# Performance work log

Measured on AMD Instinct MI355X. Metric: run time of the kernel, lower is better.

The kernel has to match this reference:

```python
import jax, jax.numpy as jnp
from jax import lax

D_MODEL = 1024
BATCH = 4
SEQ = 4096
DEPTH = 2

N_AB_LAYERS = (DEPTH + 1) // 2
N_C_LAYERS = DEPTH // 2

RG_WIDTH = D_MODEL
RG_BLOCKS = 8
RG_BLOCK_DIM = RG_WIDTH // RG_BLOCKS
RG_CONV = 4
RG_C = 8.0

HG_WIDTH = D_MODEL
HG_HEAD_DIM = 128
HG_HEADS = HG_WIDTH // HG_HEAD_DIM
HG_CHUNK = 64

AB_IN_WIDTH = 2 * RG_WIDTH + 4 * HG_WIDTH
AB_MIX_WIDTH = RG_WIDTH + HG_WIDTH
AB_SPLITS = [RG_WIDTH, 2 * RG_WIDTH, 2 * RG_WIDTH + HG_WIDTH,
             2 * RG_WIDTH + 2 * HG_WIDTH, 2 * RG_WIDTH + 3 * HG_WIDTH]

RW_WIDTH = 2 * D_MODEL
RW_HEAD_DIM = 64
RW_HEADS = RW_WIDTH // RW_HEAD_DIM
RW_LORA = 64

RMS_EPS = 1e-6
GN_EPS = 64e-5


def rms_norm(x, g):
    x32 = x.astype(jnp.float32)
    y = x32 * lax.rsqrt(jnp.mean(x32 * x32, axis=-1, keepdims=True) + RMS_EPS)
    return (y * g.astype(jnp.float32)).astype(x.dtype)


def causal_depthwise_conv(x, w, b):
    c = x.shape[-1]
    y = lax.conv_general_dilated(
        x, w.astype(x.dtype)[:, None, :], window_strides=(1,),
        padding=[(RG_CONV - 1, 0)], dimension_numbers=("NWC", "WIO", "NWC"),
        feature_group_count=c)
    return y + b.astype(x.dtype)


def rg_lru(x, w_a, b_a, w_x, b_x, lam):
    bsz, s, _ = x.shape
    xb = x.reshape(bsz, s, RG_BLOCKS, RG_BLOCK_DIM)
    gate_r = jax.nn.sigmoid(jnp.einsum("bsnc,ncd->bsnd", xb, w_a).reshape(bsz, s, RG_WIDTH) + b_a)
    gate_i = jax.nn.sigmoid(jnp.einsum("bsnc,ncd->bsnd", xb, w_x).reshape(bsz, s, RG_WIDTH) + b_x)
    log_a = -RG_C * gate_r * jax.nn.softplus(-lam)
    a = jnp.exp(log_a)
    mult = jnp.sqrt(-jnp.expm1(2.0 * log_a))
    u = mult * (gate_i * x)

    def combine(left, right):
        return (left[0] * right[0], right[0] * left[1] + right[1])

    _, h = lax.associative_scan(combine, (a, u), axis=1)
    return h


def hgrn2_mix(q, f_pre, v, lb):
    bsz, s, _ = q.shape
    n = s // HG_CHUNK
    log_f = jnp.log(lb + (1.0 - lb) * jax.nn.sigmoid(f_pre))
    k = (1.0 - lb) * jax.nn.sigmoid(-f_pre)

    def to_chunks(t):
        return t.reshape(bsz, n, HG_CHUNK, HG_HEADS, HG_HEAD_DIM).transpose(0, 3, 1, 2, 4)

    q, k, v, log_f = to_chunks(q), to_chunks(k), to_chunks(v), to_chunks(log_f)
    cum = jnp.cumsum(log_f, axis=3)
    total = cum[:, :, :, -1:, :]
    q_dec = q * jnp.exp(cum)
    k_inv = k * jnp.exp(-cum)
    k_end = k * jnp.exp(total - cum)
    causal = jnp.tril(jnp.ones((HG_CHUNK, HG_CHUNK), dtype=bool))
    scores = jnp.where(causal, jnp.einsum("bhnld,bhnmd->bhnlm", q_dec, k_inv), 0.0)
    o_intra = jnp.einsum("bhnlm,bhnme->bhnle", scores, v)

    def step(state, inp):
        q_c, k_c, v_c, dec_c = inp
        o_c = jnp.einsum("bhld,bhde->bhle", q_c, state)
        state = state * dec_c[..., None] + jnp.einsum("bhld,bhle->bhde", k_c, v_c)
        return state, o_c

    xs = (jnp.moveaxis(q_dec, 2, 0), jnp.moveaxis(k_end, 2, 0), jnp.moveaxis(v, 2, 0),
          jnp.moveaxis(jnp.exp(total[:, :, :, 0, :]), 2, 0))
    state0 = jnp.zeros((bsz, HG_HEADS, HG_HEAD_DIM, HG_HEAD_DIM), jnp.float32)
    _, o_inter = lax.scan(step, state0, xs)
    o = o_intra + jnp.moveaxis(o_inter, 0, 2)
    return o.transpose(0, 2, 3, 1, 4).reshape(bsz, s, HG_HEADS, HG_HEAD_DIM)


def rglru_hgrn2_layer(h, norm_g, w_in, conv_w, conv_b, w_a, b_a, w_x, b_x, lam, lb, hg_g, w_out):
    bsz, s, _ = h.shape
    u = rms_norm(h, norm_g).astype(jnp.float32)
    z = u @ w_in
    xa, ga, q, f_pre, iv, gb = jnp.split(z, AB_SPLITS, axis=-1)
    xa = causal_depthwise_conv(xa, conv_w, conv_b)
    ya = rg_lru(xa, w_a, b_a, w_x, b_x, lam) * jax.nn.silu(ga)
    o = hgrn2_mix(q, f_pre, iv, lb)
    o = o * lax.rsqrt(jnp.mean(o * o, axis=-1, keepdims=True) + RMS_EPS) * hg_g
    yb = o.reshape(bsz, s, HG_WIDTH) * jax.nn.silu(gb)
    out = jnp.concatenate([ya, yb], axis=-1) @ w_out
    return h + out.astype(h.dtype)


def rwkv7_scan(r, decay, k, v, kk, a):
    bsz = r.shape[0]

    def step(state, inp):
        r_t, w_t, k_t, v_t, kk_t, a_t = inp
        s_kk = jnp.einsum("bhvk,bhk->bhv", state, kk_t)
        state = (state * w_t[:, :, None, :]
                 - s_kk[..., None] * (kk_t * a_t)[:, :, None, :]
                 + v_t[..., None] * k_t[:, :, None, :])
        y_t = jnp.einsum("bhvk,bhk->bhv", state, r_t)
        return state, y_t

    xs = tuple(jnp.moveaxis(t, 1, 0) for t in (r, decay, k, v, kk, a))
    state0 = jnp.zeros((bsz, RW_HEADS, RW_HEAD_DIM, RW_HEAD_DIM), jnp.float32)
    _, y = lax.scan(step, state0, xs)
    return jnp.moveaxis(y, 0, 1)


def rwkv7_layer(h, norm_g, mu, w_r, w_k, w_v, w_g, w0, w1, w2, a0, a1, a2,
                k_k, k_a, r_k, lnx_g, lnx_b, w_o):
    bsz, s, _ = h.shape
    u = rms_norm(h, norm_g).astype(jnp.float32)
    delta = jnp.pad(u, ((0, 0), (1, 0), (0, 0)))[:, :-1] - u
    mu = mu.astype(jnp.float32)
    x_r, x_w, x_k, x_v, x_a, x_g = (u + delta * mu[i] for i in range(6))

    def heads(t):
        return t.reshape(bsz, s, RW_HEADS, RW_HEAD_DIM)

    r = x_r @ w_r
    k_raw = x_k @ w_k
    v = x_v @ w_v
    gate = jax.nn.silu(x_g @ w_g)
    w_log = -jax.nn.softplus(-(w0 + jnp.tanh(x_w @ w1) @ w2)) - 0.5
    decay = jnp.exp(-jnp.exp(w_log))
    a = jax.nn.sigmoid(a0 + (x_a @ a1) @ a2)
    kk = heads(k_raw * k_k)
    kk = kk / jnp.maximum(jnp.sqrt(jnp.sum(kk * kk, axis=-1, keepdims=True)), 1e-12)
    k = heads(k_raw * (1.0 + (a - 1.0) * k_a))
    r, v, decay, a = heads(r), heads(v), heads(decay), heads(a)
    y = rwkv7_scan(r, decay, k, v, kk, a)
    mean = jnp.mean(y, axis=-1, keepdims=True)
    var = jnp.mean(jnp.square(y - mean), axis=-1, keepdims=True)
    y = ((y - mean) * lax.rsqrt(var + GN_EPS)).reshape(bsz, s, RW_WIDTH) * lnx_g + lnx_b
    bonus = (jnp.sum(r * k * r_k, axis=-1, keepdims=True) * v).reshape(bsz, s, RW_WIDTH)
    out = ((y + bonus) * gate) @ w_o
    return h + out.astype(h.dtype)


def setup_inputs(seed: int = 0) -> dict:
    key = jax.random.key(seed)
    ks = iter(jax.random.split(key, 40))
    f32 = jnp.float32

    def nrm(shape, scale):
        return jax.random.normal(next(ks), shape, f32) * scale

    x = nrm((BATCH, SEQ, D_MODEL), 1.0)
    ab_norm_g = 1.0 + nrm((N_AB_LAYERS, D_MODEL), 0.02)
    ab_w_in = nrm((N_AB_LAYERS, D_MODEL, AB_IN_WIDTH), D_MODEL ** -0.5)
    rg_conv_w = nrm((N_AB_LAYERS, RG_CONV, RG_WIDTH), RG_CONV ** -0.5)
    rg_conv_b = nrm((N_AB_LAYERS, RG_WIDTH), 0.02)
    rg_w_a = nrm((N_AB_LAYERS, RG_BLOCKS, RG_BLOCK_DIM, RG_BLOCK_DIM), RG_BLOCK_DIM ** -0.5)
    rg_b_a = nrm((N_AB_LAYERS, RG_WIDTH), 0.02)
    rg_w_x = nrm((N_AB_LAYERS, RG_BLOCKS, RG_BLOCK_DIM, RG_BLOCK_DIM), RG_BLOCK_DIM ** -0.5)
    rg_b_x = nrm((N_AB_LAYERS, RG_WIDTH), 0.02)
    a_pow = jax.random.uniform(next(ks), (N_AB_LAYERS, RG_WIDTH), f32, minval=0.9, maxval=0.999)
    p = a_pow ** (1.0 / RG_C)
    rg_lambda = jnp.log(p) - jnp.log1p(-p)
    hg_lb_logits = nrm((N_AB_LAYERS + 1, HG_WIDTH), 0.1)
    hg_norm_g = 1.0 + nrm((N_AB_LAYERS, HG_HEAD_DIM), 0.02)
    ab_w_out = nrm((N_AB_LAYERS, AB_MIX_WIDTH, D_MODEL), AB_MIX_WIDTH ** -0.5)

    c_norm_g = 1.0 + nrm((N_C_LAYERS, D_MODEL), 0.02)
    c_mu = jax.random.uniform(next(ks), (N_C_LAYERS, 6, D_MODEL), f32)
    c_w_r = nrm((N_C_LAYERS, D_MODEL, RW_WIDTH), D_MODEL ** -0.5)
    c_w_k = nrm((N_C_LAYERS, D_MODEL, RW_WIDTH), D_MODEL ** -0.5)
    c_w_v = nrm((N_C_LAYERS, D_MODEL, RW_WIDTH), D_MODEL ** -0.5)
    c_w_g = nrm((N_C_LAYERS, D_MODEL, RW_WIDTH), D_MODEL ** -0.5)
    c_w0 = jnp.linspace(-6.0, -1.0, RW_WIDTH, dtype=f32)[None, :] + nrm((N_C_LAYERS, RW_WIDTH), 0.1)
    c_w1 = nrm((N_C_LAYERS, D_MODEL, RW_LORA), D_MODEL ** -0.5)
    c_w2 = nrm((N_C_LAYERS, RW_LORA, RW_WIDTH), 0.5 * RW_LORA ** -0.5)
    c_a0 = nrm((N_C_LAYERS, RW_WIDTH), 0.1)
    c_a1 = nrm((N_C_LAYERS, D_MODEL, RW_LORA), D_MODEL ** -0.5)
    c_a2 = nrm((N_C_LAYERS, RW_LORA, RW_WIDTH), RW_LORA ** -0.5)
    c_k_k = 0.85 + nrm((N_C_LAYERS, RW_WIDTH), 0.02)
    c_k_a = 1.0 + nrm((N_C_LAYERS, RW_WIDTH), 0.02)
    c_r_k = nrm((N_C_LAYERS, RW_HEADS, RW_HEAD_DIM), 0.1)
    c_lnx_g = 1.0 + nrm((N_C_LAYERS, RW_WIDTH), 0.02)
    c_lnx_b = nrm((N_C_LAYERS, RW_WIDTH), 0.02)
    c_w_o = nrm((N_C_LAYERS, RW_WIDTH, D_MODEL), RW_WIDTH ** -0.5)
    final_g = 1.0 + nrm((D_MODEL,), 0.02)
    return {
        "x": x, "ab_norm_g": ab_norm_g, "ab_w_in": ab_w_in, "rg_conv_w": rg_conv_w,
        "rg_conv_b": rg_conv_b, "rg_w_a": rg_w_a, "rg_b_a": rg_b_a, "rg_w_x": rg_w_x,
# ... rest of the reference not shown
```

## Files before the change

### kernel.hip

```cpp
#define PROBE 0
#include <hip/hip_runtime.h>
#include <hip/hip_cooperative_groups.h>
#include <cstdio>
#include <cstring>
#include <cstdint>
namespace cg = cooperative_groups;
namespace pg8 {
#define PG8_LAS __attribute__((address_space(3)))
typedef unsigned short bf16_t;
typedef short bf16x8 __attribute__((ext_vector_type(8)));
typedef float f32x4 __attribute__((ext_vector_type(4)));
typedef unsigned u32x4 __attribute__((ext_vector_type(4)));
constexpr int BM = 256, BK = 64, HALF = 128, HTB = HALF * BK * 2  , STAGE_BYTES = 8 * HTB, NXCD = 8, WGM = 8;

__host__ __device__ __forceinline__ int lds_byte(int r, int c) { const int st = (r >> 4) * 2 + (c >> 5), rr = r & 15, cc = c & 31, ob = rr * 64 + cc * 2; return st * 1024 + (ob ^ (((ob >> 9) & 1) << 5)); }
__host__ __device__ __forceinline__ void stage_rc(int b, int& R, int& C) { const int st = b / 1024, sb = b % 1024, swz = sb ^ (((sb >> 9) & 1) << 5); R = (st >> 1) * 16 + swz / 64; C = (st & 1) * 32 + (swz % 64) / 2; }
__host__ __device__ __forceinline__ int perm32(int rho) { const int n = rho >> 4, i = rho & 15; return 8 * (i >> 2) + 4 * n + (i & 3); }

struct Unit { int pm, pn; };
struct Gemm { const bf16_t* A; const bf16_t* Bt; int M, N, K, lda; };

struct StaticOrder {
    int nM, nN, nwg, G, c;
    __host__ __device__ void init(int M, int N, int G_, int c_) { nM = M / BM; nN = N / BM; nwg = nM * nN; G = G_; c = c_; }
// ... 210 lines not shown
            PG8_WAIT_V(6); PG8_BAR; PG8_MMA(1, 1, At, B1); PG8_BAR;
            }
        }
        if constexpr (ALIGN_EPI) { if (wr == 0) PG8_BAR; }
        if constexpr (!Epi::AFTER_DRAIN) { E(acc, cur, wr, wc, fr, fq); S.done(cur); }
        if (!has_next) break;
#pragma unroll
        for (int a = 0; a < 2; ++a)
#pragma unroll
            for (int b = 0; b < 2; ++b)
#pragma unroll
                for (int m = 0; m < 4; ++m)
#pragma unroll
                    for (int n = 0; n < 2; ++n) acc[a][b][m][n] = (f32x4){0.f, 0.f, 0.f, 0.f};
        cur = nxt; cA = nA; cB = nB; ++ui;
        if constexpr (ALIGN_EPI) { if (wr == 1) PG8_BAR; }
    }
    PG8_WAIT_V(0);
    if constexpr (!ALIGN_EPI) { if (wr == 0) PG8_BAR; }
    PG8_BAR;
    if constexpr (Epi::AFTER_DRAIN) { E.fused(acc, cur, wr, wc, fr, fq, lds, wid, lane); S.done(cur); }
#undef PG8_SA
#undef PG8_SB
#undef PG8_STAGE
#undef PG8_LDA
#undef PG8_LDB
#undef PG8_MMA
#undef PG8_WAIT_V
#undef PG8_WAIT_L
#undef PG8_BAR
#undef PG8_SCHED
}
}
#define GAS __attribute__((address_space(1)))
#define LAS __attribute__((address_space(3)))
typedef unsigned short bf16_t;
typedef short bf16x8 __attribute__((ext_vector_type(8)));
typedef float f32x4 __attribute__((ext_vector_type(4)));
typedef unsigned u32x4 __attribute__((ext_vector_type(4)));
typedef unsigned u32x2 __attribute__((ext_vector_type(2)));
typedef float f32x2 __attribute__((ext_vector_type(2)));
constexpr int NT = 512, PROWS6 = 8192;
constexpr int T = 16384, SEQ = 4096, D = 1024, ZW = 6144;
constexpr size_t MiB = 1u << 20;
constexpr size_t WS_DEC = 0;
constexpr size_t WS_Z = 4 * MiB;
constexpr size_t WS_WIN = 196 * MiB, WS_WOUT = 208 * MiB, WS_RGA = 212 * MiB, WS_RGX = 212 * MiB + 256 * 1024;
constexpr size_t WS_OI = 213 * MiB;
constexpr size_t WS_A2 = 4 * MiB;
constexpr size_t WS_R = 68 * MiB;
constexpr size_t WS_V = 132 * MiB;
constexpr size_t WS_WC = 196 * MiB, WS_WO = 229 * MiB, WS_LW = 233 * MiB, WS_LA = 235 * MiB;
constexpr size_t WS_W2T = 237 * MiB, WS_A2T = 237 * MiB + 256 * 1024, WS_GR = 238 * MiB, WS_ST = 239 * MiB, WS_XG = 241 * MiB;
constexpr size_t WS_BAR = 2 * MiB;
constexpr int LDS_BYTES = 147456, LDS_MISC = 147456 - 64;

struct Params { const GAS float* in[32]; GAS float* out; GAS unsigned char* ws; long long dry; };
#ifndef PROBE
#define PROBE 0
#endif
enum { I_X = 0, I_ABG, I_WIN, I_CONVW, I_CONVB, I_RGWA, I_RGBA, I_RGWX, I_RGBX, I_LAM, I_LB, I_HGG, I_WOUT, I_CNG, I_MU, I_WR, I_WK, I_WV, I_WG, I_W0, I_W1, I_W2, I_A0, I_A1, I_A2, I_KK, I_KA, I_RK, I_LNG, I_LNB, I_WO, I_FG };

__device__ __forceinline__ unsigned f2bf(float f) { unsigned u = __float_as_uint(f); return (u + 0x7fffu + ((u >> 16) & 1u)) >> 16; }
__device__ __forceinline__ float bf2f(unsigned h) { return __uint_as_float(h << 16); }
__device__ __forceinline__ unsigned pk2(float lo, float hi) { return f2bf(lo) | (f2bf(hi) << 16); }
__device__ __forceinline__ float sigmf(float x) { return __builtin_amdgcn_rcpf(1.0f + __expf(-x)); }
__device__ __forceinline__ float wave_sum(float v) {
#pragma unroll
    for (int o = 1; o < 64; o <<= 1) v += __shfl_xor(v, o);
    return v;
}
#define OPQ_TID unsigned char* WSP = launder_ws(((unsigned char*)p.ws)); int tid = threadIdx.x; asm volatile("" : "+v"(tid)); const int lane = tid & 63, wave = __builtin_amdgcn_readfirstlane(tid >> 6); (void)lane; (void)wave
__device__ __forceinline__ unsigned char* launder_ws(unsigned char* w) { const unsigned long long v = (unsigned long long)w; unsigned lo = __builtin_amdgcn_readfirstlane((unsigned)v), hi = __builtin_amdgcn_readfirstlane((unsigned)(v >> 32)); asm volatile("" : "+s"(lo), "+s"(hi)); return (unsigned char*)(GAS unsigned char*)(((unsigned long long)hi << 32) | lo); }
#define MFMA16(a, b, c) __builtin_amdgcn_mfma_f32_16x16x32_bf16((a), (b), (c), 0, 0, 0)

__device__ __forceinline__ void tr_item(const float* src, int ld_src, bf16_t* dst, int ld_dst, const float* sc, int scmode, LAS float* scr, int kb, int nb, int lane) {
    const int k0 = 64 * kb, n0 = 32 * nb;
#pragma unroll
    for (int i = 0; i < 8; ++i) { const int kk = 8 * i + (lane >> 3), c4 = (lane & 7) * 4; f32x4 v = *(const f32x4*)(src + (size_t)(k0 + kk) * ld_src + n0 + c4);
        if (sc) { const float m_ = sc[k0 + kk]; v = v * (scmode ? m_ : (1.0f - m_)); }
        scr[kk * 33 + c4] = v.x; scr[kk * 33 + c4 + 1] = v.y; scr[kk * 33 + c4 + 2] = v.z; scr[kk * 33 + c4 + 3] = v.w; }
    asm volatile("s_waitcnt lgkmcnt(0)" ::: "memory");
    const int c = lane & 7;
#pragma unroll
    for (int j = 0; j < 4; ++j) { const int n = (lane >> 3) + 8 * j; const LAS float* s = scr + (8 * c) * 33 + n;
        u32x4 o; o.x = pk2(s[0 * 33], s[1 * 33]); o.y = pk2(s[2 * 33], s[3 * 33]); o.z = pk2(s[4 * 33], s[5 * 33]); o.w = pk2(s[6 * 33], s[7 * 33]);
        *(u32x4*)(dst + (size_t)(n0 + n) * ld_dst + k0 + 8 * c) = o; }
    asm volatile("s_waitcnt lgkmcnt(0)" ::: "memory");
}
__device__ __forceinline__ void tr_item2(const float* src, int ld_src, bf16_t* dst0, bf16_t* dst1, int ld_dst, const float* mu, LAS float* scr, int kb, int nb, int lane) {
    const int k0 = 64 * kb, n0 = 32 * nb;
#pragma unroll
    for (int i = 0; i < 8; ++i) { const int kk = 8 * i + (lane >> 3), c4 = (lane & 7) * 4; const f32x4 v = *(const f32x4*)(src + (size_t)(k0 + kk) * ld_src + n0 + c4);
        scr[kk * 33 + c4] = v.x; scr[kk * 33 + c4 + 1] = v.y; scr[kk * 33 + c4 + 2] = v.z; scr[kk * 33 + c4 + 3] = v.w; }
    asm volatile("s_waitcnt lgkmcnt(0)" ::: "memory");
    const int c = lane & 7;
    const f32x4 m0 = *(const f32x4*)(mu + k0 + 8 * c), m1 = *(const f32x4*)(mu + k0 + 8 * c + 4);
#pragma unroll
    for (int j = 0; j < 4; ++j) { const int n = (lane >> 3) + 8 * j; const LAS float* s = scr + (8 * c) * 33 + n;
        const float s0 = s[0], s1 = s[33], s2 = s[66], s3 = s[99], s4 = s[132], s5 = s[165], s6 = s[198], s7 = s[231];
        u32x4 o; o.x = pk2(s0 * m0.x, s1 * m0.y); o.y = pk2(s2 * m0.z, s3 * m0.w); o.z = pk2(s4 * m1.x, s5 * m1.y); o.w = pk2(s6 * m1.z, s7 * m1.w);
        *(u32x4*)(dst1 + (size_t)(n0 + n) * ld_dst + k0 + 8 * c) = o;
        o.x = pk2(s0 * (1.0f - m0.x), s1 * (1.0f - m0.y)); o.y = pk2(s2 * (1.0f - m0.z), s3 * (1.0f - m0.w)); o.z = pk2(s4 * (1.0f - m1.x), s5 * (1.0f - m1.y)); o.w = pk2(s6 * (1.0f - m1.z), s7 * (1.0f - m1.w));
        *(u32x4*)(dst0 + (size_t)(n0 + n) * ld_dst + k0 + 8 * c) = o; }
    asm volatile("s_waitcnt lgkmcnt(0)" ::: "memory");
}
__device__ __forceinline__ void rms_row(const float* xrow, const float* g, int lane, u32x2 (&o)[4]) {
    f32x4 v[4]; float s = 0.f;
#pragma unroll
    for (int j = 0; j < 4; ++j) { v[j] = *((const f32x4*)xrow + lane + 64 * j); s += (v[j].x * v[j].x + v[j].y * v[j].y) + (v[j].z * v[j].z + v[j].w * v[j].w); }
    const float rs = rsqrtf(wave_sum(s) * (1.0f / 1024.0f) + 1e-6f);
#pragma unroll
    for (int j = 0; j < 4; ++j) { const f32x4 gg = *((const f32x4*)g + lane + 64 * j); o[j].x = pk2(v[j].x * rs * gg.x, v[j].y * rs * gg.y); o[j].y = pk2(v[j].z * rs * gg.z, v[j].w * rs * gg.w); }
}

__device__ __forceinline__ void p0_prologue(const Params& p, LAS unsigned char* lds, int G, int bid) {
    OPQ_TID; const int gw = bid * 8 + wave, ngw = G * 8;
    LAS float* scr = (LAS float*)(lds + wave * 16384);
    bf16_t* WinT = (bf16_t*)(WSP + WS_WIN); bf16_t* WoutT = (bf16_t*)(WSP + WS_WOUT); bf16_t* RGA = (bf16_t*)(WSP + WS_RGA); bf16_t* RGX = (bf16_t*)(WSP + WS_RGX);
    constexpr int IA = 16 * 192, IB = 32 * 32, IC = 64;
    for (int it = gw; it < IA + IB + 2 * IC; it += ngw) {
        int r = it;
        if (r < IA) { tr_item(((const float*)p.in[I_WIN]), ZW, WinT, 1024, nullptr, 0, scr, r / 192, r % 192, lane); continue; } r -= IA;
        if (r < IB) { tr_item(((const float*)p.in[I_WOUT]), 1024, WoutT, 2048, nullptr, 0, scr, r / 32, r % 32, lane); continue; } r -= IB;
        const float* src = (r < IC) ? ((const float*)p.in[I_RGWA]) : ((const float*)p.in[I_RGWX]); bf16_t* dst = (r < IC) ? RGA : RGX; if (r >= IC) r -= IC;
        const int blk = r >> 3, q = r & 7;
        tr_item(src + blk * 16384, 128, dst + blk * 16384, 128, nullptr, 0, scr, q >> 2, q & 3, lane);
    }
    bf16_t* U0 = (bf16_t*)((float*)p.out);
    for (int m = gw; m < T; m += ngw) { u32x2 o[4]; rms_row(((const float*)p.in[I_X]) + (size_t)m * D, ((const float*)p.in[I_ABG]), lane, o);
#pragma unroll
        for (int j = 0; j < 4; ++j) *((u32x2*)(U0 + (size_t)m * D) + lane + 64 * j) = o[j]; }
}

__device__ __forceinline__ void rg_a_prefetch(const bf16_t* Z, int unit, int tid, u32x4 (&pre)[3]) {
    const int b = unit >> 9, n = (unit >> 3) & 63, j = unit & 7; const int tok0 = b * SEQ + n * 64, ch0 = j * 128;
#pragma unroll
    for (int q = 0; q < 3; ++q) { const int i = tid + q * NT; const int row = i >> 4, cc = i & 15; pre[q] = (u32x4){0u, 0u, 0u, 0u};
        if (i < 67 * 16 && (n > 0 || row >= 3)) pre[q] = *(const u32x4*)(Z + (size_t)(tok0 - 3 + row) * ZW + ch0 + 8 * cc); }
}
__device__ __forceinline__ void rg_a_unit(const Params& p, LAS unsigned char* lds, int unit, int next_unit, u32x4 (&pre)[3]) {
    OPQ_TID;
    LAS float* XC = (LAS float*)lds; LAS float* AA = (LAS float*)(lds + 32768); LAS bf16_t* XB = (LAS bf16_t*)(lds + 65536); LAS bf16_t* XR = (LAS bf16_t*)(lds + 82944);
    LAS float* SUMP = (LAS float*)(lds + 82944); LAS float* SUMH = SUMP + 512; LAS bf16_t* HT = XB; LAS bf16_t* PT = (LAS bf16_t*)(lds + 87040);
    const int b = unit >> 9, n = (unit >> 3) & 63, j = unit & 7;
    const int tok0 = b * SEQ + n * 64, ch0 = j * 128;
    const bf16_t* Z = (const bf16_t*)(WSP + WS_Z);
#pragma unroll
    for (int q = 0; q < 3; ++q) { const int i = tid + q * NT; if (i < 67 * 16) *(LAS u32x4*)(XR + (i >> 4) * 136 + 8 * (i & 15)) = pre[q]; }
    __syncthreads();
    if (next_unit < 2048) rg_a_prefetch(Z, next_unit, tid, pre);
    const int c = tid & 127, sub = tid >> 7;
    {
        const int ch = ch0 + c;
        const float w0 = ((const float*)p.in[I_CONVW])[ch], w1 = ((const float*)p.in[I_CONVW])[1024 + ch], w2 = ((const float*)p.in[I_CONVW])[2048 + ch], w3 = ((const float*)p.in[I_CONVW])[3072 + ch], cb = ((const float*)p.in[I_CONVB])[ch];
        const LAS bf16_t* xr = XR + (sub * 16) * 136 + c;
        float xm3 = bf2f(xr[0]), xm2 = bf2f(xr[136]), xm1 = bf2f(xr[272]);
#pragma unroll
        for (int i = 0; i < 16; ++i) { const float x = bf2f(xr[(i + 3) * 136]); const float y = w0 * xm3 + w1 * xm2 + w2 * xm1 + w3 * x + cb;
            XC[(sub * 16 + i) * 128 + c] = y; XB[(sub * 16 + i) * 136 + c] = (bf16_t)f2bf(y); xm3 = xm2; xm2 = xm1; xm1 = x; }
    }
    __syncthreads();
    {
        const int fr = lane & 15, fq = lane >> 4;
        const bf16_t* WA = (const bf16_t*)(WSP + WS_RGA) + j * 16384 + (16 * wave + fr) * 128 + 8 * fq;
        const bf16_t* WX = (const bf16_t*)(WSP + WS_RGX) + j * 16384 + (16 * wave + fr) * 128 + 8 * fq;
        f32x4 accA[4], accX[4];
#pragma unroll
        for (int m = 0; m < 4; ++m) { accA[m] = (f32x4){0.f, 0.f, 0.f, 0.f}; accX[m] = (f32x4){0.f, 0.f, 0.f, 0.f}; }
#pragma unroll
        for (int k = 0; k < 4; ++k) { const bf16x8 bA = *(const bf16x8*)(WA + 32 * k), bX = *(const bf16x8*)(WX + 32 * k);
#pragma unroll
            for (int m = 0; m < 4; ++m) { const bf16x8 a = *(const LAS bf16x8*)(XB + (16 * m + fr) * 136 + 32 * k + 8 * fq); accA[m] = MFMA16(a, bA, accA[m]); accX[m] = MFMA16(a, bX, accX[m]); } }
        const int cl = 16 * wave + fr, ch = ch0 + cl;
        const float ba = ((const float*)p.in[I_RGBA])[ch], bx = ((const float*)p.in[I_RGBX])[ch], lam = ((const float*)p.in[I_LAM])[ch];
// ... 134 lines not shown
#undef HGB_LOAD
#undef HGB_STEP
}
__device__ __forceinline__ void rg_b_unit(const Params& p, int unit) {
    OPQ_TID;
    const int b = unit >> 7, n = (unit >> 1) & 63, ch = (unit & 1) * 512 + 8 * (tid & 63), r8 = tid >> 6;
    const bf16_t* HL = (const bf16_t*)((float*)p.out) + (size_t)b * SEQ * D + ch; const bf16_t* PC = HL + (size_t)T * D;
    bf16_t* Z = (bf16_t*)(WSP + WS_Z) + (size_t)(b * SEQ + n * 64) * ZW + ch;
    float carry[8];
#pragma unroll
    for (int i = 0; i < 8; ++i) carry[i] = 0.f;
    int m0 = 0;
    for (; m0 + 4 <= n; m0 += 4) { u32x4 pp[4], hh4[4];
#pragma unroll
        for (int i = 0; i < 4; ++i) { const size_t o = (size_t)((m0 + i) * 64 + 63) * D; pp[i] = *(const u32x4*)(PC + o); hh4[i] = *(const u32x4*)(HL + o); }
#pragma unroll
        for (int i = 0; i < 4; ++i)
#pragma unroll
            for (int c = 0; c < 4; ++c) { carry[2 * c] = carry[2 * c] * bf2f(pp[i][c] & 0xffffu) + bf2f(hh4[i][c] & 0xffffu); carry[2 * c + 1] = carry[2 * c + 1] * bf2f(pp[i][c] >> 16) + bf2f(hh4[i][c] >> 16); } }
    for (; m0 < n; ++m0) { const size_t o = (size_t)(m0 * 64 + 63) * D; const u32x4 pp = *(const u32x4*)(PC + o), hh4 = *(const u32x4*)(HL + o);
#pragma unroll
        for (int c = 0; c < 4; ++c) { carry[2 * c] = carry[2 * c] * bf2f(pp[c] & 0xffffu) + bf2f(hh4[c] & 0xffffu); carry[2 * c + 1] = carry[2 * c + 1] * bf2f(pp[c] >> 16) + bf2f(hh4[c] >> 16); } }
#pragma unroll 4
    for (int tq = 0; tq < 8; ++tq) { const int t = 8 * tq + r8; const size_t o = (size_t)(n * 64 + t) * D;
        const u32x4 hv = *(const u32x4*)(HL + o), pv = *(const u32x4*)(PC + o), gv = *(const u32x4*)(Z + (size_t)t * ZW + 1024); u32x4 ov;
#pragma unroll
        for (int c = 0; c < 4; ++c) { const float h0 = bf2f(hv[c] & 0xffffu) + bf2f(pv[c] & 0xffffu) * carry[2 * c], h1 = bf2f(hv[c] >> 16) + bf2f(pv[c] >> 16) * carry[2 * c + 1];
            const float g0 = bf2f(gv[c] & 0xffffu), g1 = bf2f(gv[c] >> 16); ov[c] = pk2(h0 * g0 * sigmf(g0), h1 * g1 * sigmf(g1)); }
        *(u32x4*)(Z + (size_t)t * ZW) = ov; }
}
__device__ __forceinline__ float row16_sum_p4(float x) {
    x += __int_as_float(__builtin_amdgcn_update_dpp(0, __float_as_int(x), 0xB1, 0xf, 0xf, true)); x += __int_as_float(__builtin_amdgcn_update_dpp(0, __float_as_int(x), 0x4E, 0xf, 0xf, true));
    x += __int_as_float(__builtin_amdgcn_update_dpp(0, __float_as_int(x), 0x141, 0xf, 0xf, true)); x += __int_as_float(__builtin_amdgcn_update_dpp(0, __float_as_int(x), 0x140, 0xf, 0xf, true)); return x; }
__device__ __forceinline__ void p4_finalize(const Params& p, int G, int bid) {
    OPQ_TID; const int gw = bid * 8 + wave, ngw = G * 8;
    bf16_t* Z = (bf16_t*)(WSP + WS_Z); const bf16_t* OI = (const bf16_t*)(WSP + WS_OI);
    const int l16 = lane & 15, pr = lane >> 4;
    const f32x4 g0 = *(const f32x4*)(((const float*)p.in[I_HGG]) + 8 * l16), g1 = *(const f32x4*)(((const float*)p.in[I_HGG]) + 8 * l16 + 4);
    for (int it = gw; it < T * 2; it += ngw) { const int tok = it >> 1, h = (it & 1) * 4 + pr;
        const u32x4 ov = *(const u32x4*)(OI + (size_t)tok * D + h * 128 + 8 * l16); const u32x4 gv = *(const u32x4*)(Z + (size_t)tok * ZW + 5120 + h * 128 + 8 * l16);
        float o[8], gb[8]; float ss = 0.f;
#pragma unroll
        for (int c = 0; c < 4; ++c) { o[2 * c] = bf2f(ov[c] & 0xffffu); o[2 * c + 1] = bf2f(ov[c] >> 16); gb[2 * c] = bf2f(gv[c] & 0xffffu); gb[2 * c + 1] = bf2f(gv[c] >> 16); ss += o[2 * c] * o[2 * c] + o[2 * c + 1] * o[2 * c + 1]; }
        const float rs = rsqrtf(row16_sum_p4(ss) * (1.0f / 128.0f) + 1e-6f);
        u32x4 w;
#pragma unroll
        for (int c = 0; c < 4; ++c) { const float ga = c < 2 ? g0[2 * c] : g1[2 * c - 4], gbq = c < 2 ? g0[2 * c + 1] : g1[2 * c - 3];
            w[c] = pk2(o[2 * c] * rs * ga * gb[2 * c] * sigmf(gb[2 * c]), o[2 * c + 1] * rs * gbq * gb[2 * c + 1] * sigmf(gb[2 * c + 1])); }
        *(u32x4*)(Z + (size_t)tok * ZW + 1024 + h * 128 + 8 * l16) = w; }
}
__device__ __forceinline__ void p6_prologue(const Params& p, LAS unsigned char* lds, int G, int bid) {
    OPQ_TID; const int gw = bid * 8 + wave, ngw = G * 8;
    LAS float* scr = (LAS float*)(lds + wave * 16384);
    constexpr int IP = 4096, IL = 64, IO = 1024, I2 = 128;
    for (int i = gw * 64 + lane; i < (int)(MiB / 16); i += ngw * 64) ((u32x4*)(WSP + WS_GR))[i] = (u32x4){0u, 0u, 0u, 0u};
    for (int i = gw * 64 + lane; i < (int)(MiB / 32); i += ngw * 64) ((u32x4*)(WSP + WS_XG))[i] = (u32x4){0u, 0u, 0u, 0u};
    for (int it = gw; it < IP + IL + IO + I2; it += ngw) {
        int r = it;
        if (r < IP) { const int pj = r >> 10, q = r & 1023;
            const int muidx = pj == 0 ? 0 : (pj == 1 ? 2 : (pj == 2 ? 3 : 5));
            bf16_t* dst = (bf16_t*)(WSP + WS_WC) + (size_t)(pj * 2048) * 2048;
            tr_item2(((const float*)p.in[I_WR + pj]), 2048, dst, dst + 1024, 2048, ((const float*)p.in[I_MU]) + muidx * 1024, scr, q >> 6, q & 63, lane); continue; }
        r -= IP;
        if (r < IL) { const int wh = r >> 5, q = r & 31;
            const float* src = wh ? ((const float*)p.in[I_A1]) : ((const float*)p.in[I_W1]); bf16_t* dst = (bf16_t*)(WSP + WS_WC) + (size_t)(8192 + wh * 64) * 2048;
            tr_item2(src, 64, dst, dst + 1024, 2048, ((const float*)p.in[I_MU]) + (wh ? 4 : 1) * 1024, scr, q >> 1, q & 1, lane); continue; }
        r -= IL;
        if (r >= IO) { r -= IO; const int wh = r >> 6, nb = r & 63; tr_item(wh ? ((const float*)p.in[I_A2]) : ((const float*)p.in[I_W2]), 2048, (bf16_t*)(WSP + (wh ? WS_A2T : WS_W2T)), 64, nullptr, 0, scr, 0, nb, lane); continue; }
        tr_item(((const float*)p.in[I_WO]), 1024, (bf16_t*)(WSP + WS_WO), 2048, nullptr, 0, scr, r >> 5, r & 31, lane);
    }
    bf16_t* A2 = (bf16_t*)(WSP + WS_A2);
    for (int m = gw; m < T; m += ngw) { u32x2 o[4]; rms_row(((float*)p.out) + (size_t)m * D, ((const float*)p.in[I_CNG]), lane, o); const int bb = m >> 12, t = m & (SEQ - 1);
        const size_t cr = (size_t)(t >> 11) * PROWS6 + bb * 2048 + (t & 2047);
        const size_t cn = (size_t)((t + 1) >> 11) * PROWS6 + bb * 2048 + ((t + 1) & 2047);
#pragma unroll
        for (int j = 0; j < 4; ++j) { *((u32x2*)(A2 + cr * 2048) + lane + 64 * j) = o[j];
            if (t + 1 < SEQ) *((u32x2*)(A2 + cn * 2048 + 1024) + lane + 64 * j) = o[j];
            if (t == 0) *((u32x2*)(A2 + cr * 2048 + 1024) + lane + 64 * j) = (u32x2){0u, 0u}; } }
}
template <int CTRL> __device__ __forceinline__ float dpp_add(float x) { const int y = __builtin_amdgcn_update_dpp(0, __float_as_int(x), CTRL, 0xf, 0xf, true); return x + __int_as_float(y); }
__device__ __forceinline__ f32x4 bf4(u32x2 v) { return (f32x4){bf2f(v.x & 0xffffu), bf2f(v.x >> 16), bf2f(v.y & 0xffffu), bf2f(v.y >> 16)}; }
__device__ __forceinline__ float afma(float a, float b, float c) { float d; asm("v_fma_f32 %0, %1, %2, %3" : "=v"(d) : "v"(a), "v"(b), "v"(c)); return d; }
__device__ __forceinline__ float anfma(float a, float b, float c) { float d; asm("v_fma_f32 %0, -%1, %2, %3" : "=v"(d) : "v"(a), "v"(b), "v"(c)); return d; }
__device__ __forceinline__ float amul(float a, float b) { float d; asm("v_mul_f32 %0, %1, %2" : "=v"(d) : "v"(a), "v"(b)); return d; }
__device__ __forceinline__ f32x2 pkmul(f32x2 a, f32x2 b) { f32x2 d; asm("v_pk_mul_f32 %0, %1, %2" : "=v"(d) : "v"(a), "v"(b)); return d; }
__device__ __forceinline__ f32x2 pkfma(f32x2 a, f32x2 b, f32x2 c) { f32x2 d; asm("v_pk_fma_f32 %0, %1, %2, %3" : "=v"(d) : "v"(a), "v"(b), "v"(c)); return d; }
__device__ __forceinline__ f32x2 pkmul_bl(f32x2 s, f32x2 b) { f32x2 d; asm("v_pk_mul_f32 %0, %1, %2 op_sel_hi:[0,1]" : "=v"(d) : "v"(s), "v"(b)); return d; }
__device__ __forceinline__ f32x2 pknfma_bl(f32x2 s, f32x2 b, f32x2 c) { f32x2 d; asm("v_pk_fma_f32 %0, %1, %2, %3 op_sel_hi:[0,1,1] neg_lo:[1,0,0] neg_hi:[1,0,0]" : "=v"(d) : "v"(s), "v"(b), "v"(c)); return d; }
constexpr int RSTR = 68;
constexpr int REC_ARR = 32 * RSTR;
constexpr int REC_BUF = 5 * REC_ARR;
constexpr int L_REC = 0, L_YY = 87040, L_VV = 103424, L_GG = 119808, L_RKP = 136192, L_SSP = 137216, L_STT = 137728, L_CST = 137984;
constexpr int PROWS = 8192;
#define SCAN_BAR do { asm volatile("s_waitcnt lgkmcnt(0)" ::: "memory"); __builtin_amdgcn_s_barrier(); asm volatile("" ::: "memory"); } while (0)
__device__ __forceinline__ void scan_half(const Params& p, LAS unsigned char* lds, int pi, int rh, int pass) {
    OPQ_TID;
    LAS float* REC = (LAS float*)(lds + L_REC); LAS float* YY = (LAS float*)(lds + L_YY); LAS float* VV = (LAS float*)(lds + L_VV); LAS float* GG = (LAS float*)(lds + L_GG);
    LAS float* RKP = (LAS float*)(lds + L_RKP); LAS float* SSP = (LAS float*)(lds + L_SSP); LAS float* STT = (LAS float*)(lds + L_STT); LAS float* CST = (LAS float*)(lds + L_CST);
    const int b = pi >> 5, hg = pi & 31, colg = hg * 64;
    const bf16_t* Rb = (const bf16_t*)(WSP + WS_R); const bf16_t* Kb = Rb + (size_t)PROWS * 2048; bf16_t* Vb = (bf16_t*)(WSP + WS_V); const bf16_t* Gb = Vb + (size_t)PROWS * 2048;
    const bf16_t* LWb = (const bf16_t*)(WSP + WS_LW) + (size_t)pass * PROWS * 64; const bf16_t* LAb = (const bf16_t*)(WSP + WS_LA) + (size_t)pass * PROWS * 64;
    unsigned long long* GR = (unsigned long long*)(WSP + WS_GR);
    const size_t rowb = (size_t)b * 2048;
    __syncthreads();
    if (tid < 64) { CST[tid] = ((const float*)p.in[I_W0])[colg + tid]; CST[64 + tid] = ((const float*)p.in[I_A0])[colg + tid]; CST[128 + tid] = ((const float*)p.in[I_KK])[colg + tid]; CST[192 + tid] = ((const float*)p.in[I_KA])[colg + tid]; CST[256 + tid] = ((const float*)p.in[I_RK])[colg + tid];
                    CST[320 + tid] = ((const float*)p.in[I_LNG])[colg + tid]; CST[384 + tid] = ((const float*)p.in[I_LNB])[colg + tid]; }
    __syncthreads();
    const int fr = lane & 15, fq = lane >> 4;
    if (wave < 4) {
        const int j = lane & 7, rowl = 8 * wave + (lane >> 3);
        float* stp = (float*)(WSP + WS_ST) + ((size_t)(pi * 64 + 32 * rh + rowl)) * 64 + 8 * j;
        f32x2 P01 = (f32x2){0.f, 0.f}, P23 = P01, P45 = P01, P67 = P01;
        if (pass == 1) { const f32x4 a = *(const f32x4*)stp, c = *(const f32x4*)(stp + 4); P01 = a.xy; P23 = a.zw; P45 = c.xy; P67 = c.zw; }
        const bool first = (lane & 7) == 0;
        SCAN_BAR;
        for (int it = 0; it < 66; ++it) {
            if (it < 64) {
                const LAS float* rec = REC + (it & 1) * REC_BUF + 8 * j; const LAS float* vvp = VV + (it & 3) * 1024 + rowl; LAS float* yyp = YY + (it & 3) * 1024 + rowl;
                const LAS float* ssp = SSP + (it & 1) * 64 + 2 * (lane & 31);
                const float inv2 = __builtin_amdgcn_rcpf(fmaxf(ssp[0] + ssp[1], 1e-24f));
                f32x4 Rkk[2][2], Rw[2][2], Rka[2][2], Rkm[2][2], Rr[2][2]; float Rv[2];
#define LOADREC(slot, s) do { const LAS float* rs_ = rec + (s) * RSTR; \
                    Rkk[slot][0] = *(const LAS f32x4*)(rs_); Rkk[slot][1] = *(const LAS f32x4*)(rs_ + 4); Rw[slot][0] = *(const LAS f32x4*)(rs_ + REC_ARR); Rw[slot][1] = *(const LAS f32x4*)(rs_ + REC_ARR + 4); \
                    Rka[slot][0] = *(const LAS f32x4*)(rs_ + 2 * REC_ARR); Rka[slot][1] = *(const LAS f32x4*)(rs_ + 2 * REC_ARR + 4); Rkm[slot][0] = *(const LAS f32x4*)(rs_ + 3 * REC_ARR); Rkm[slot][1] = *(const LAS f32x4*)(rs_ + 3 * REC_ARR + 4); \
                    Rr[slot][0] = *(const LAS f32x4*)(rs_ + 4 * REC_ARR); Rr[slot][1] = *(const LAS f32x4*)(rs_ + 4 * REC_ARR + 4); Rv[slot] = vvp[(s) * 32]; } while (0)
                LOADREC(0, 0);
                float yp = 0.f, yk0 = 0.f, yk1 = 0.f, yk2 = 0.f, yk3 = 0.f;
#define YSHIFT(YK) do { YK = __int_as_float(__builtin_amdgcn_update_dpp(__float_as_int(yp), __float_as_int(YK), 0x111, 0xf, 0xf, false)); YK = first ? yp : YK; } while (0)
#pragma unroll
                for (int s = 0; s < 32; ++s) {
                    const int c = s & 1;
// ... 188 lines not shown
    cg::grid_group grid = cg::this_grid();
    const int G = gridDim.x, bid = blockIdx.x;
    if (threadIdx.x < 16) ((LAS unsigned*)(lds + LDS_MISC))[threadIdx.x] = 0u;
    __syncthreads();
    if (threadIdx.x == 0) *(LAS unsigned long long*)(lds + LDS_MISC + 16) = (unsigned long long)(((unsigned char*)p.ws) + WS_BAR);
    __syncthreads();
    (void)xcd_barrier_post((unsigned*)(((unsigned char*)p.ws) + WS_BAR), (volatile LAS unsigned*)(lds + LDS_MISC));
#define XBAR() do { XcdBarrier xb_; xb_.bar = nullptr; xb_.x = 0u; xb_.st = (volatile LAS unsigned*)(lds + LDS_MISC); xcd_barrier(xb_); } while (0)
#if PROBE == 7
    p0_prologue(p, lds, G, bid);
#endif
    p0_prologue(p, lds, G, bid);
    grid.sync();
    { pg8::Gemm g{(const bf16_t*)((float*)p.out), (const bf16_t*)(wsl() + WS_WIN), T, ZW, D, D}; pg8::StaticOrder S; S.init(T, ZW, G, bid); pg8::EpiBf16 E{(bf16_t*)(wsl() + WS_Z), ZW};
      pg8::gemm_phase<pg8::EpiBf16, pg8::StaticOrder, true, true>(lds, g, S, E); }
    XBAR();
#if PROBE == 3
    { u32x4 pre[3]; if (bid < 2048) rg_a_prefetch((const bf16_t*)(wsl() + WS_Z), bid, threadIdx.x, pre); for (int u = bid; u < 2048; u += G) rg_a_unit(p, lds, u, u + G, pre); }
    { u32x4 pre[6]; if (bid < 2048) hg_a_prefetch((const bf16_t*)(wsl() + WS_Z), bid, threadIdx.x, pre); for (int u = bid; u < 2048; u += G) hg_a_unit(p, lds, u, u + G, pre); }
    XBAR();
#endif
    { u32x4 pre[3]; if (bid < 2048) rg_a_prefetch((const bf16_t*)(wsl() + WS_Z), bid, threadIdx.x, pre); for (int u = bid; u < 2048; u += G) rg_a_unit(p, lds, u, u + G, pre); }
    { u32x4 pre[6]; if (bid < 2048) hg_a_prefetch((const bf16_t*)(wsl() + WS_Z), bid, threadIdx.x, pre); for (int u = bid; u < 2048; u += G) hg_a_unit(p, lds, u, u + G, pre); }
    XBAR();
#if PROBE == 2
    for (int u = bid; u < 256; u += G) hg_b_item(p, lds, u, p.dry != 0);
    XBAR();
#endif
#if PROBE == 6
    for (int u = bid; u < 512; u += G) rg_b_unit(p, u);
    XBAR();
#endif
#if PROBE == 4
    for (int q = 0; q < 16; ++q) XBAR();
#endif
    for (int u = bid; u < 256; u += G) { const int it_ = (G == 256) ? ((((u & 7) + 8 * (u >> 6)) << 3) | ((u >> 3) & 7)) : u; hg_b_item(p, lds, it_); }
    for (int u = bid; u < 512; u += G) rg_b_unit(p, u);
    XBAR();
#if PROBE == 8
    p4_finalize(p, G, bid);
#endif
    p4_finalize(p, G, bid);
    XBAR();
    { pg8::Gemm g{(const bf16_t*)(wsl() + WS_Z), (const bf16_t*)(wsl() + WS_WOUT), T, D, 2048, ZW}; pg8::StaticOrder S; S.init(T, D, G, bid); pg8::EpiResF32 E{((const float*)p.in[I_X]), ((float*)p.out), D, 0, 0};
      pg8::gemm_phase<pg8::EpiResF32, pg8::StaticOrder, true, true>(lds, g, S, E); }
    XBAR();
#if PROBE == 9
    p6_prologue(p, lds, G, bid);
#endif
    p6_prologue(p, lds, G, bid);
    XBAR();
#pragma unroll 1
    for (int pass = 0; pass < 2; ++pass) {
        { const int N = pass ? 8192 : 8448; pg8::Gemm g{(const bf16_t*)(wsl() + WS_A2) + (size_t)pass * 8192 * 2048, (const bf16_t*)(wsl() + WS_WC), 8192, N, 2048, 2048}; pg8::LoraOrder S; S.init(8192, N, G, bid, pass ? 0 : 32);
          pg8::EpiL1 E{(bf16_t*)(wsl() + WS_R), (bf16_t*)(wsl() + WS_LW) + (size_t)pass * 8192 * 64, (bf16_t*)(wsl() + WS_LA) + (size_t)pass * 8192 * 64};
          pg8::gemm_phase<pg8::EpiL1, pg8::LoraOrder, true, true>(lds, g, S, E); }
        XBAR();
        for (int u0 = 0; u0 < 256; u0 += G) { const int u = u0 + bid; if (u < 256) { int pi, rh; if (G == 256) { pi = (u & 7) + 8 * (u >> 4); rh = (u >> 3) & 1; } else { pi = u >> 1; rh = u & 1; } scan_half(p, lds, pi, rh, pass); } }
        XBAR();
    }
    if (G == 256) {
        pg8::Gemm g{(const bf16_t*)(wsl() + WS_A2), (const bf16_t*)(wsl() + WS_WO), T, D, 2048, 2048}; pg8::StaticOrder S; S.init(T, D, G, bid); pg8::EpiFinalNorm E{((float*)p.out), ((const float*)p.in[I_FG]), (unsigned long long*)(wsl() + WS_XG), D};
        pg8::gemm_phase<pg8::EpiFinalNorm, pg8::StaticOrder, false, true>(lds, g, S, E);
    } else {
        { pg8::Gemm g{(const bf16_t*)(wsl() + WS_A2), (const bf16_t*)(wsl() + WS_WO), T, D, 2048, 2048}; pg8::StaticOrder S; S.init(T, D, G, bid); pg8::EpiResF32 E{((float*)p.out), ((float*)p.out), D, 1, 0};
          pg8::gemm_phase<pg8::EpiResF32, pg8::StaticOrder, true, true>(lds, g, S, E); }
        XBAR();
        p10_final(p, G, bid);
    }
}

extern "C" void kernel_launch(void* const* d_in, const int* in_sizes, int n_in, void* d_out, int out_size, void* d_ws, size_t ws_size, hipStream_t stream) {
    static int grid = 0;
    if (grid == 0) {
        int dev = 0, cus = 0, per_cu = 0;
        if (n_in != 32 || out_size != T * D || ws_size < 256 * MiB) { fprintf(stderr, "kernel_launch: unexpected shapes (n_in %d out %d ws %zu)\n", n_in, out_size, ws_size); grid = -1; return; }
        if (hipGetDevice(&dev) != hipSuccess || hipDeviceGetAttribute(&cus, hipDeviceAttributeMultiprocessorCount, dev) != hipSuccess) { grid = -1; return; }
        if (hipFuncSetAttribute((const void*)mk_fwd, hipFuncAttributeMaxDynamicSharedMemorySize, LDS_BYTES) != hipSuccess) { fprintf(stderr, "hipFuncSetAttribute failed\n"); grid = -1; return; }
        if (hipOccupancyMaxActiveBlocksPerMultiprocessor(&per_cu, (const void*)mk_fwd, NT, LDS_BYTES) != hipSuccess || per_cu < 1) fprintf(stderr, "occupancy query: %d\n", per_cu);
        (void)hipGetLastError();
        grid = cus;
    }
    if (grid < 0) return;
    if (hipMemsetAsync((char*)d_ws + WS_BAR, 0, 16384, stream) != hipSuccess) { fprintf(stderr, "memset failed\n"); return; }
    Params p{};
    p.dry = 1;
    for (int i = 0; i < 32; ++i) memcpy(&p.in[i], &d_in[i], sizeof(void*));
    memcpy(&p.out, &d_out, sizeof(void*)); memcpy(&p.ws, &d_ws, sizeof(void*));
    void* args[] = {&p};
    hipError_t e = hipLaunchCooperativeKernel((const void*)mk_fwd, dim3(grid), dim3(NT), args, LDS_BYTES, stream);
    if (e != hipSuccess) fprintf(stderr, "cooperative launch failed: %s (grid %d)\n", hipGetErrorString(e), grid);
}
```

Measured before the change: 1.837 ms.

## Fuse RWKV LoRA down-projection into layer-1 prologue instead of widened GEMM

Removes the extra 256 LoRA columns (w1/a1 weights) from the main RWKV projection GEMM so it becomes a square 8192-wide problem with a static tile order. The LoRA down-projection (including the tanh on the decay path) is now computed in the p6 prologue: each block normalizes a 64-token tile, then runs a small LDS-staged MFMA GEMM over the mixed inputs. The transposed LoRA weights are prepared earlier, in the layer-0 prologue, at a new workspace offset. This trades an uneven GEMM tail for per-tile extra syncs and an extra recomputed previous row per tile.

```diff
diff --git a/kernel.hip b/kernel.hip
--- a/kernel.hip
+++ b/kernel.hip
@@ -286,6 +286,7 @@
 constexpr size_t WS_V = 132 * MiB;
 constexpr size_t WS_WC = 196 * MiB, WS_WO = 229 * MiB, WS_LW = 233 * MiB, WS_LA = 235 * MiB;
 constexpr size_t WS_W2T = 237 * MiB, WS_A2T = 237 * MiB + 256 * 1024, WS_GR = 238 * MiB, WS_ST = 239 * MiB, WS_XG = 241 * MiB;
+constexpr size_t WS_WL = 246 * MiB;
 constexpr size_t WS_BAR = 2 * MiB;
 constexpr int LDS_BYTES = 147456, LDS_MISC = 147456 - 64;
 
@@ -352,9 +353,12 @@
     OPQ_TID; const int gw = bid * 8 + wave, ngw = G * 8;
     LAS float* scr = (LAS float*)(lds + wave * 16384);
     bf16_t* WinT = (bf16_t*)(WSP + WS_WIN); bf16_t* WoutT = (bf16_t*)(WSP + WS_WOUT); bf16_t* RGA = (bf16_t*)(WSP + WS_RGA); bf16_t* RGX = (bf16_t*)(WSP + WS_RGX);
-    constexpr int IA = 16 * 192, IB = 32 * 32, IC = 64;
-    for (int it = gw; it < IA + IB + 2 * IC; it += ngw) {
+    constexpr int IA = 16 * 192, IB = 32 * 32, IC = 64, IL0 = 64;
+    for (int it = gw; it < IA + IB + 2 * IC + IL0; it += ngw) {
         int r = it;
+        if (r >= IA + IB + 2 * IC) { r -= IA + IB + 2 * IC; const int wh = r >> 5, q = r & 31;
+            bf16_t* dst = (bf16_t*)(WSP + WS_WL) + (size_t)(wh * 64) * 2048;
+            tr_item2(wh ? ((const float*)p.in[I_A1]) : ((const float*)p.in[I_W1]), 64, dst, dst + 1024, 2048, ((const float*)p.in[I_MU]) + (wh ? 4 : 1) * 1024, scr, q >> 1, q & 1, lane); continue; }
         if (r < IA) { tr_item(((const float*)p.in[I_WIN]), ZW, WinT, 1024, nullptr, 0, scr, r / 192, r % 192, lane); continue; } r -= IA;
         if (r < IB) { tr_item(((const float*)p.in[I_WOUT]), 1024, WoutT, 2048, nullptr, 0, scr, r / 32, r % 32, lane); continue; } r -= IB;
         const float* src = (r < IC) ? ((const float*)p.in[I_RGWA]) : ((const float*)p.in[I_RGWX]); bf16_t* dst = (r < IC) ? RGA : RGX; if (r >= IC) r -= IC;
@@ -595,7 +599,7 @@
 __device__ __forceinline__ void p6_prologue(const Params& p, LAS unsigned char* lds, int G, int bid) {
     OPQ_TID; const int gw = bid * 8 + wave, ngw = G * 8;
     LAS float* scr = (LAS float*)(lds + wave * 16384);
-    constexpr int IP = 4096, IL = 64, IO = 1024, I2 = 128;
+    constexpr int IP = 4096, IL = 0, IO = 1024, I2 = 128;
     for (int i = gw * 64 + lane; i < (int)(MiB / 16); i += ngw * 64) ((u32x4*)(WSP + WS_GR))[i] = (u32x4){0u, 0u, 0u, 0u};
     for (int i = gw * 64 + lane; i < (int)(MiB / 32); i += ngw * 64) ((u32x4*)(WSP + WS_XG))[i] = (u32x4){0u, 0u, 0u, 0u};
     for (int it = gw; it < IP + IL + IO + I2; it += ngw) {
@@ -605,21 +609,55 @@
             bf16_t* dst = (bf16_t*)(WSP + WS_WC) + (size_t)(pj * 2048) * 2048;
             tr_item2(((const float*)p.in[I_WR + pj]), 2048, dst, dst + 1024, 2048, ((const float*)p.in[I_MU]) + muidx * 1024, scr, q >> 6, q & 63, lane); continue; }
         r -= IP;
-        if (r < IL) { const int wh = r >> 5, q = r & 31;
-            const float* src = wh ? ((const float*)p.in[I_A1]) : ((const float*)p.in[I_W1]); bf16_t* dst = (bf16_t*)(WSP + WS_WC) + (size_t)(8192 + wh * 64) * 2048;
-            tr_item2(src, 64, dst, dst + 1024, 2048, ((const float*)p.in[I_MU]) + (wh ? 4 : 1) * 1024, scr, q >> 1, q & 1, lane); continue; }
-        r -= IL;
         if (r >= IO) { r -= IO; const int wh = r >> 6, nb = r & 63; tr_item(wh ? ((const float*)p.in[I_A2]) : ((const float*)p.in[I_W2]), 2048, (bf16_t*)(WSP + (wh ? WS_A2T : WS_W2T)), 64, nullptr, 0, scr, 0, nb, lane); continue; }
         tr_item(((const float*)p.in[I_WO]), 1024, (bf16_t*)(WSP + WS_WO), 2048, nullptr, 0, scr, r >> 5, r & 31, lane);
     }
     bf16_t* A2 = (bf16_t*)(WSP + WS_A2);
-    for (int m = gw; m < T; m += ngw) { u32x2 o[4]; rms_row(((float*)p.out) + (size_t)m * D, ((const float*)p.in[I_CNG]), lane, o); const int bb = m >> 12, t = m & (SEQ - 1);
-        const size_t cr = (size_t)(t >> 11) * PROWS6 + bb * 2048 + (t & 2047);
-        const size_t cn = (size_t)((t + 1) >> 11) * PROWS6 + bb * 2048 + ((t + 1) & 2047);
-#pragma unroll
-        for (int j = 0; j < 4; ++j) { *((u32x2*)(A2 + cr * 2048) + lane + 64 * j) = o[j];
-            if (t + 1 < SEQ) *((u32x2*)(A2 + cn * 2048 + 1024) + lane + 64 * j) = o[j];
-            if (t == 0) *((u32x2*)(A2 + cr * 2048 + 1024) + lane + 64 * j) = (u32x2){0u, 0u}; } }
+    const int fr = lane & 15, fq = lane >> 4;
+    for (int tile = bid; tile < T / 64; tile += G) {
+        const int m0 = tile * 64;
+        for (int i = (wave == 0 && (m0 & (SEQ - 1)) != 0) ? -1 : 0; i < 8; ++i) { const int m = (i < 0) ? m0 - 1 : m0 + 8 * wave + i;
+            u32x2 o[4]; rms_row(((float*)p.out) + (size_t)m * D, ((const float*)p.in[I_CNG]), lane, o); const int bb = m >> 12, t = m & (SEQ - 1);
+            const size_t cr = (size_t)(t >> 11) * PROWS6 + bb * 2048 + (t & 2047);
+            const size_t cn = (size_t)((t + 1) >> 11) * PROWS6 + bb * 2048 + ((t + 1) & 2047);
+#pragma unroll
+            for (int j = 0; j < 4; ++j) { if (i >= 0) *((u32x2*)(A2 + cr * 2048) + lane + 64 * j) = o[j];
+                if (t + 1 < SEQ) *((u32x2*)(A2 + cn * 2048 + 1024) + lane + 64 * j) = o[j];
+                if (t == 0) *((u32x2*)(A2 + cr * 2048 + 1024) + lane + 64 * j) = (u32x2){0u, 0u}; } }
+        __syncthreads();
+        { const int t0 = m0 & (SEQ - 1), bb = m0 >> 12; const size_t cr0 = (size_t)(t0 >> 11) * PROWS6 + bb * 2048 + (t0 & 2047);
+          const int mt = wave & 3, nh = wave >> 2;
+          LAS bf16_t* LA_ = (LAS bf16_t*)lds; LAS bf16_t* LB_ = (LAS bf16_t*)(lds + 64 * 264 * 2);
+          const bf16_t* ga = A2 + cr0 * 2048; const bf16_t* gb = (const bf16_t*)(WSP + WS_WL);
+          u32x4 pa_[4], pb_[8];
+#define LORA_LOAD(kc) do { _Pragma("unroll") for (int q = 0; q < 4; ++q) { const int i = tid + q * NT; pa_[q] = *(const u32x4*)(ga + (size_t)(i >> 5) * 2048 + (kc) * 256 + 8 * (i & 31)); } \
+              _Pragma("unroll") for (int q = 0; q < 8; ++q) { const int i = tid + q * NT; pb_[q] = *(const u32x4*)(gb + (size_t)(i >> 5) * 2048 + (kc) * 256 + 8 * (i & 31)); } } while (0)
+          LORA_LOAD(0);
+          f32x4 acc[4];
+#pragma unroll
+          for (int nt = 0; nt < 4; ++nt) acc[nt] = (f32x4){0.f, 0.f, 0.f, 0.f};
+#pragma unroll 1
+          for (int kc = 0; kc < 8; ++kc) {
+#pragma unroll
+              for (int q = 0; q < 4; ++q) { const int i = tid + q * NT; *(LAS u32x4*)(LA_ + (i >> 5) * 264 + 8 * (i & 31)) = pa_[q]; }
+#pragma unroll
+              for (int q = 0; q < 8; ++q) { const int i = tid + q * NT; *(LAS u32x4*)(LB_ + (i >> 5) * 264 + 8 * (i & 31)) = pb_[q]; }
+              __syncthreads();
+              if (kc + 1 < 8) LORA_LOAD(kc + 1);
+#pragma unroll
+              for (int ks = 0; ks < 8; ++ks) { const bf16x8 a = *(const LAS bf16x8*)(LA_ + (16 * mt + fr) * 264 + 32 * ks + 8 * fq);
+#pragma unroll
+                  for (int nt = 0; nt < 4; ++nt) { const bf16x8 bfr = *(const LAS bf16x8*)(LB_ + (64 * nh + 16 * nt + fr) * 264 + 32 * ks + 8 * fq); acc[nt] = MFMA16(a, bfr, acc[nt]); } }
+              __syncthreads();
+          }
+#undef LORA_LOAD
+          bf16_t* dstb = (bf16_t*)(WSP + (nh ? WS_LA : WS_LW));
+#pragma unroll
+          for (int nt = 0; nt < 4; ++nt)
+#pragma unroll
+              for (int r = 0; r < 4; ++r) { const float v = acc[nt][r]; dstb[(cr0 + 16 * mt + 4 * fq + r) * 64 + 16 * nt + fr] = (bf16_t)f2bf(nh ? v : tanhf(v)); } }
+        __syncthreads();
+    }
 }
 template <int CTRL> __device__ __forceinline__ float dpp_add(float x) { const int y = __builtin_amdgcn_update_dpp(0, __float_as_int(x), CTRL, 0xf, 0xf, true); return x + __int_as_float(y); }
 __device__ __forceinline__ f32x4 bf4(u32x2 v) { return (f32x4){bf2f(v.x & 0xffffu), bf2f(v.x >> 16), bf2f(v.y & 0xffffu), bf2f(v.y >> 16)}; }
@@ -914,9 +952,9 @@
     XBAR();
 #pragma unroll 1
     for (int pass = 0; pass < 2; ++pass) {
-        { const int N = pass ? 8192 : 8448; pg8::Gemm g{(const bf16_t*)(wsl() + WS_A2) + (size_t)pass * 8192 * 2048, (const bf16_t*)(wsl() + WS_WC), 8192, N, 2048, 2048}; pg8::LoraOrder S; S.init(8192, N, G, bid, pass ? 0 : 32);
-          pg8::EpiL1 E{(bf16_t*)(wsl() + WS_R), (bf16_t*)(wsl() + WS_LW) + (size_t)pass * 8192 * 64, (bf16_t*)(wsl() + WS_LA) + (size_t)pass * 8192 * 64};
-          pg8::gemm_phase<pg8::EpiL1, pg8::LoraOrder, true, true>(lds, g, S, E); }
+        { pg8::Gemm g{(const bf16_t*)(wsl() + WS_A2) + (size_t)pass * 8192 * 2048, (const bf16_t*)(wsl() + WS_WC), 8192, 8192, 2048, 2048}; pg8::StaticOrder S; S.init(8192, 8192, G, bid);
+          pg8::EpiL1 E{(bf16_t*)(wsl() + WS_R), (bf16_t*)(wsl() + WS_LW), (bf16_t*)(wsl() + WS_LA)};
+          pg8::gemm_phase<pg8::EpiL1, pg8::StaticOrder, true, true>(lds, g, S, E); }
         XBAR();
         for (int u0 = 0; u0 < 256; u0 += G) { const int u = u0 + bid; if (u < 256) { int pi, rh; if (G == 256) { pi = (u & 7) + 8 * (u >> 4); rh = (u >> 3) & 1; } else { pi = u >> 1; rh = u & 1; } scan_half(p, lds, pi, rh, pass); } }
         XBAR();
```

Measured after the change: 1.826 ms. About the same (-0.6%).
